# Kernel tuning notes

Measured on AMD Instinct MI355X. Metric: run time of the kernel, lower is better.

Reference implementation:

```python
import math
import jax, jax.numpy as jnp
from jax import lax

D_MODEL = 2048
BATCH = 16
SEQ = 2048
DEPTH = 2

CHUNK = 64
EPS = 1e-6
NEG_INF = -1e30
ROPE_THETA = 500000.0

N_HEADS_A = 8
HEAD_DIM = 128
ROT_DIM = HEAD_DIM // 4
N_IDX_HEADS = 8
IDX_DIM = 64
IDX_ROT_DIM = IDX_DIM // 4
TOPK_MAX = 256
Q_BLOCK = 128
WIDTH_A = N_HEADS_A * HEAD_DIM

WIDTH_B = D_MODEL // 4
SSM_GROUP = 16
N_SSM_GROUPS = WIDTH_B // SSM_GROUP
SSM_STATE = 64

WIDTH_C = D_MODEL // 4
POOL_WINDOWS = (2, 4, 8, 16)
POOL_GROUP = WIDTH_C // 4

N_BRANCH = 3

D_FF = 5504
CONV_WIDTH = 3

Q_W = WIDTH_A
K_W = HEAD_DIM
V_W = HEAD_DIM
QI_W = N_IDX_HEADS * IDX_DIM
KI_W = IDX_DIM
WI_W = N_IDX_HEADS
U_W = WIDTH_B
P_W = WIDTH_C
IN_SPLITS = (Q_W, Q_W + K_W, Q_W + K_W + V_W, Q_W + K_W + V_W + QI_W,
             Q_W + K_W + V_W + QI_W + KI_W, Q_W + K_W + V_W + QI_W + KI_W + WI_W,
             Q_W + K_W + V_W + QI_W + KI_W + WI_W + U_W)
D_IN = Q_W + K_W + V_W + QI_W + KI_W + WI_W + U_W + P_W


def rms_norm(x, g):
    xf = x.astype(jnp.float32)
    y = xf * lax.rsqrt(jnp.mean(xf * xf, axis=-1, keepdims=True) + EPS)
    return (y * g.astype(jnp.float32)).astype(x.dtype)


def partial_rope(x, pos, rot_dim):
    half = rot_dim // 2
    inv_freq = ROPE_THETA ** (-jnp.arange(half, dtype=jnp.float32) * (2.0 / rot_dim))
    ang = pos.astype(jnp.float32)[..., None] * inv_freq
    cos = jnp.cos(ang)[:, :, None, :]
    sin = jnp.sin(ang)[:, :, None, :]
    xf = x.astype(jnp.float32)
    x1 = xf[..., :half]
    x2 = xf[..., half:rot_dim]
    out = jnp.concatenate([x1 * cos - x2 * sin, x2 * cos + x1 * sin, xf[..., rot_dim:]], axis=-1)
    return out.astype(x.dtype)


def dsa_attention(q, k, v, qi, ki, wi, n_topk):
    B, L, H, dh = q.shape
    nb = L // Q_BLOCK
    key_pos = jnp.arange(L)
    kf = k.astype(jnp.float32)
    vf = v.astype(jnp.float32)
    kif = ki.astype(jnp.float32)

    def block(args):
        bi, qb, qib, wib = args
        qpos = bi * Q_BLOCK + jnp.arange(Q_BLOCK)
        limit = (qpos // CHUNK + 1) * CHUNK
        admissible = key_pos[None, :] < limit[:, None]
        s = jnp.einsum('bqhd,bsd->bqhs', qib.astype(jnp.float32), kif) * (IDX_DIM ** -0.5)
        idx_score = jnp.einsum('bqhs,bqh->bqs', jax.nn.relu(s), wib.astype(jnp.float32))
        idx_score = jnp.where(admissible[None], idx_score, NEG_INF)
        top_val, top_idx = lax.top_k(idx_score, n_topk)
        valid = top_val > NEG_INF * 0.5
        kg = jax.vmap(lambda kk, ii: kk[ii])(kf, top_idx)
        vg = jax.vmap(lambda vv, ii: vv[ii])(vf, top_idx)
        logits = jnp.einsum('bqhd,bqkd->bqhk', qb.astype(jnp.float32), kg) * (dh ** -0.5)
        logits = jnp.where(valid[:, :, None, :], logits, NEG_INF)
        probs = jax.nn.softmax(logits, axis=-1)
        o = jnp.einsum('bqhk,bqkd->bqhd', probs, vg)
        return o.astype(q.dtype)

    qs = q.reshape(B, nb, Q_BLOCK, H, dh).transpose(1, 0, 2, 3, 4)
    qis = qi.reshape(B, nb, Q_BLOCK, N_IDX_HEADS, IDX_DIM).transpose(1, 0, 2, 3, 4)
    wis = wi.reshape(B, nb, Q_BLOCK, N_IDX_HEADS).transpose(1, 0, 2, 3)
    out = lax.map(block, (jnp.arange(nb), qs, qis, wis))
    return out.transpose(1, 0, 2, 3, 4).reshape(B, L, H * dh)


def s5_mixer(u, a_re, a_im, b_re, b_im, c_re, c_im, d_skip, log_dt, w_glu):
    B, L, _ = u.shape
    G, P, I = N_SSM_GROUPS, SSM_STATE, SSM_GROUP
    f32 = jnp.float32
    uf = u.astype(f32).reshape(B, L, G, I)
    lam = lax.complex(a_re.astype(f32), a_im.astype(f32))
    dt = jnp.exp(log_dt.astype(f32))[:, None]
    lam_bar = jnp.exp(lam * dt)
    b_bar = ((lam_bar - 1.0) / lam)[..., None] * lax.complex(b_re.astype(f32), b_im.astype(f32))
    bu = jnp.einsum('gpi,blgi->blgp', b_bar, uf.astype(jnp.complex64))
    a_elems = jnp.broadcast_to(lam_bar, (1, L, G, P))

    def combine(left, right):
        a_l, b_l = left
        a_r, b_r = right
        return a_r * a_l, a_r * b_l + b_r

    _, states = lax.associative_scan(combine, (a_elems, bu), axis=1)
    c_t = lax.complex(c_re.astype(f32), c_im.astype(f32))
    y = jnp.einsum('gip,blgp->blgi', c_t, states).real + d_skip.astype(f32).reshape(G, I) * uf
    y = jax.nn.gelu(y.reshape(B, L, WIDTH_B))
    y = y * jax.nn.sigmoid(y @ w_glu.astype(f32))
    return y.astype(u.dtype)


def pool_mixer(p, w_pool, pool_scale):
    B, L, _ = p.shape
    pf = p.astype(jnp.float32)
    cs = jnp.pad(jnp.cumsum(pf, axis=1), ((0, 0), (1, 0), (0, 0)))
    t1 = jnp.arange(1, L + 1, dtype=jnp.float32)
    outs = []
    for g, w in enumerate(POOL_WINDOWS):
        sl = slice(g * POOL_GROUP, (g + 1) * POOL_GROUP)
        upper = cs[:, 1:, sl]
        lower = jnp.pad(cs[:, :L + 1 - w, sl], ((0, 0), (w - 1, 0), (0, 0)))
        mean = (upper - lower) / jnp.minimum(t1, float(w))[None, :, None]
        outs.append(mean - pf[:, :, sl])
    pooled = jnp.stack(outs, axis=2)
    y = jnp.einsum('blgi,gio->blgo', pooled, w_pool.astype(jnp.float32)).reshape(B, L, WIDTH_C)
    return (y * pool_scale.astype(jnp.float32)).astype(p.dtype)


def hybrid_mixer(h, positions, n_topk, w_in, g_q, g_k, a_re, a_im, b_re, b_im, c_re, c_im,
                 d_skip, log_dt, w_glu, w_pool, pool_scale, p_a, p_b, p_c, w_gate, b_gate, w_out):
    B, L, _ = h.shape
    proj = h @ w_in
    q, k, v, qi, ki, wi, u, p = jnp.split(proj, IN_SPLITS, axis=-1)
    q = partial_rope(rms_norm(q.reshape(B, L, N_HEADS_A, HEAD_DIM), g_q), positions, ROT_DIM)
    k = partial_rope(rms_norm(k, g_k)[:, :, None, :], positions, ROT_DIM)[:, :, 0]
    qi = partial_rope(qi.reshape(B, L, N_IDX_HEADS, IDX_DIM), positions, IDX_ROT_DIM)
    ki = partial_rope(ki[:, :, None, :], positions, IDX_ROT_DIM)[:, :, 0]
    o_a = dsa_attention(q, k, v, qi, ki, wi * (N_IDX_HEADS ** -0.5), n_topk)
    o_b = s5_mixer(u, a_re, a_im, b_re, b_im, c_re, c_im, d_skip, log_dt, w_glu)
    o_c = pool_mixer(p, w_pool, pool_scale)
    merged = jax.nn.sigmoid(h @ w_gate[0] + b_gate[0]) * (o_a @ p_a)
    merged = merged + jax.nn.sigmoid(h @ w_gate[1] + b_gate[1]) * (o_b @ p_b)
    merged = merged + jax.nn.sigmoid(h @ w_gate[2] + b_gate[2]) * (o_c @ p_c)
    return merged @ w_out


def conv_ffn(h, w_up, conv_w, conv_b, w_down):
    L = h.shape[1]
    a, b = jnp.split(h @ w_up, 2, axis=-1)
    a_pad = jnp.pad(a, ((0, 0), (CONV_WIDTH - 1, 0), (0, 0)))
    a_conv = conv_b + a_pad[:, 0:L] * conv_w[0]
    for j in range(1, CONV_WIDTH):
        a_conv = a_conv + a_pad[:, j:j + L] * conv_w[j]
    return (jax.nn.silu(a_conv) * b) @ w_down


def setup_inputs(seed: int = 0) -> dict:
    key = jax.random.key(seed)
    ks = jax.random.split(key, 40)
    f32 = jnp.float32
    G, P, I = N_SSM_GROUPS, SSM_STATE, SSM_GROUP

    def nrm(k, shape, scale):
        return jax.random.normal(k, shape, f32) * scale

    x = nrm(ks[0], (BATCH, SEQ, D_MODEL), 1.0)
    c = nrm(ks[1], (BATCH, D_MODEL), 1.0)
    offsets = jax.random.randint(ks[2], (BATCH, 1), 0, 64) * CHUNK
    positions = (offsets + jnp.arange(SEQ, dtype=jnp.int32)[None, :]).astype(jnp.int32)
    return {
        "x": x,
        "c": c,
        "positions": positions,
        "w_ada": nrm(ks[3], (DEPTH, D_MODEL, 6 * D_MODEL), 0.5 * D_MODEL ** -0.5),
        "b_ada": nrm(ks[4], (DEPTH, 6 * D_MODEL), 0.02),
        "g_norm1": 1.0 + nrm(ks[5], (DEPTH, D_MODEL), 0.02),
        "g_norm2": 1.0 + nrm(ks[6], (DEPTH, D_MODEL), 0.02),
        "w_in": nrm(ks[7], (DEPTH, D_MODEL, D_IN), D_MODEL ** -0.5),
        "g_q": 1.0 + nrm(ks[8], (DEPTH, HEAD_DIM), 0.02),
        "g_k": 1.0 + nrm(ks[9], (DEPTH, HEAD_DIM), 0.02),
        "a_re": -0.5 * (1.0 + nrm(ks[10], (DEPTH, G, P), 0.01)),
        "a_im": math.pi * jnp.arange(P, dtype=f32)[None, None, :] + nrm(ks[11], (DEPTH, G, P), 0.01),
        "b_re": nrm(ks[12], (DEPTH, G, P, I), (2.0 * I) ** -0.5),
        "b_im": nrm(ks[13], (DEPTH, G, P, I), (2.0 * I) ** -0.5),
        "c_re": nrm(ks[14], (DEPTH, G, I, P), (2.0 * P) ** -0.5),
        "c_im": nrm(ks[15], (DEPTH, G, I, P), (2.0 * P) ** -0.5),
        "d_skip": nrm(ks[16], (DEPTH, WIDTH_B), 1.0),
        "log_dt": jax.random.uniform(ks[17], (DEPTH, G), f32, math.log(1e-3), math.log(1e-1)),
        "w_glu": nrm(ks[18], (DEPTH, WIDTH_B, WIDTH_B), WIDTH_B ** -0.5),
        "w_pool": nrm(ks[19], (DEPTH, 4, POOL_GROUP, POOL_GROUP), POOL_GROUP ** -0.5),
        "pool_scale": 1.0 + nrm(ks[20], (DEPTH, WIDTH_C), 0.02),
        "p_a": nrm(ks[21], (DEPTH, WIDTH_A, D_MODEL), WIDTH_A ** -0.5),
        "p_b": nrm(ks[22], (DEPTH, WIDTH_B, D_MODEL), WIDTH_B ** -0.5),
        "p_c": nrm(ks[23], (DEPTH, WIDTH_C, D_MODEL), WIDTH_C ** -0.5),
        "w_gate": nrm(ks[24], (DEPTH, N_BRANCH, D_MODEL, D_MODEL), D_MODEL ** -0.5),
        "b_gate": nrm(ks[25], (DEPTH, N_BRANCH, D_MODEL), 0.02),
        "w_out": nrm(ks[26], (DEPTH, D_MODEL, D_MODEL), D_MODEL ** -0.5),
        "w_up": nrm(ks[27], (DEPTH, D_MODEL, 2 * D_FF), D_MODEL ** -0.5),
        "conv_w": nrm(ks[28], (DEPTH, CONV_WIDTH, D_FF), CONV_WIDTH ** -0.5),
        "conv_b": nrm(ks[29], (DEPTH, D_FF), 0.02),
        "w_down": nrm(ks[30], (DEPTH, D_FF, D_MODEL), D_FF ** -0.5),
    }


def reference(x, c, positions, w_ada, b_ada, g_norm1, g_norm2, w_in, g_q, g_k, a_re, a_im,
              b_re, b_im, c_re, c_im, d_skip, log_dt, w_glu, w_pool, pool_scale, p_a, p_b, p_c,
              w_gate, b_gate, w_out, w_up, conv_w, conv_b, w_down):
    L = x.shape[1]
    n_topk = min(TOPK_MAX, L // 4)
    c_act = jax.nn.silu(c)
    for l in range(DEPTH):
        mod = c_act @ w_ada[l] + b_ada[l]
        sh1, sc1, gt1, sh2, sc2, gt2 = [m[:, None, :] for m in jnp.split(mod, 6, axis=-1)]
        h = rms_norm(x, g_norm1[l]) * (1.0 + sc1) + sh1
        mix = hybrid_mixer(h, positions, n_topk, w_in[l], g_q[l], g_k[l], a_re[l], a_im[l],
                           b_re[l], b_im[l], c_re[l], c_im[l], d_skip[l], log_dt[l], w_glu[l],
                           w_pool[l], pool_scale[l], p_a[l], p_b[l], p_c[l], w_gate[l],
                           b_gate[l], w_out[l])
        x = x + gt1 * mix
        h = rms_norm(x, g_norm2[l]) * (1.0 + sc2) + sh2
        x = x + gt2 * conv_ffn(h, w_up[l], conv_w[l], conv_b[l], w_down[l])
    return x
```

## Files before the change

### kernel.hip

```cpp
#include <hip/hip_runtime.h>
#include <hip/hip_cooperative_groups.h>
#include <cstdio>
#include <cstdint>
namespace cg = cooperative_groups;

#ifndef MK_PER_PHASE
#define MK_PER_PHASE 0
#endif

typedef unsigned short bf16_t;
typedef short bf16x8 __attribute__((ext_vector_type(8)));
typedef float f32x4 __attribute__((ext_vector_type(4)));
typedef float f32x2 __attribute__((ext_vector_type(2)));
typedef float f32x16 __attribute__((ext_vector_type(16)));
typedef unsigned u32x4 __attribute__((ext_vector_type(4)));
typedef unsigned u32x2 __attribute__((ext_vector_type(2)));
#define LAS __attribute__((address_space(3)))

constexpr int BATCH = 16, SEQ = 2048, DM = 2048, MROWS = BATCH * SEQ, DIN = 2888, DFF = 5504;
constexpr int N1 = 9216;
constexpr float EPS = 1e-6f;
constexpr int NPHASE = 21;

constexpr size_t MiB = 1u << 20;
// ... 147 lines not shown
            return;
        }
        if (pn >= 12) {
            const int c0 = (pn - 12) * 256 + 64 * wc;
            f32x4 bz[2][2];
#pragma unroll
            for (int bj = 0; bj < 2; ++bj) { bz[bj][0] = *(const f32x4*)(bgate + c0 + 32 * bj + 8 * fq); bz[bj][1] = *(const f32x4*)(bgate + c0 + 32 * bj + 8 * fq + 4); }
            unsigned char* gb = (unsigned char*)gates + c0;
#pragma unroll
            for (int ai = 0; ai < 2; ++ai)
#pragma unroll
                for (int m = 0; m < 4; ++m) {
#pragma unroll
                    for (int bj = 0; bj < 2; ++bj) { uint2 q; unsigned w[2];
#pragma unroll
                        for (int n = 0; n < 2; ++n) { unsigned t = 0u;
#pragma unroll
                            for (int e = 0; e < 4; ++e) t |= (unsigned)(sigmoidf_(acc[ai][bj][m][n][e] + bz[bj][n][e]) * 255.f + 0.5f) << (8 * e);
                            w[n] = t; }
                        q.x = w[0]; q.y = w[1];
                        *(LAS u32x2*)(sb + fr * 80 + 32 * bj + 8 * fq) = (u32x2){q.x, q.y}; }
                    LDS_FENCE();
                    { const int r = lane >> 2, sg = lane & 3; const u32x4 v = *(const LAS u32x4*)(sb + r * 80 + sg * 16);
                      *(u32x4*)(gb + (size_t)(rowb + ai * 128 + m * 16 + r) * 6144 + sg * 16) = v; }
                    LDS_FENCE();
                }
            return;
        }
        bf16_t* base; int ld;
        if (pn < 4) { base = ocat + pn * 256 + 64 * wc; ld = 2048; }
        else if (pn == 4) { base = (wc < 2 ? kn : vv) + 64 * (wc & 1); ld = 128; }
        else if (pn < 7) { base = qi + (pn - 5) * 256 + 64 * wc; ld = 512; }
        else if (pn == 7) { base = ki; ld = 64; }
        else if (pn < 10) { base = u + (pn - 8) * 256 + 64 * wc; ld = 512; }
        else { base = p + (pn - 10) * 256 + 64 * wc; ld = 512; }
#pragma unroll
        for (int ai = 0; ai < 2; ++ai)
#pragma unroll
            for (int m = 0; m < 4; ++m) {
#pragma unroll
                for (int bj = 0; bj < 2; ++bj) { const uint4 pk_ = pack8(acc[ai][bj][m][0], acc[ai][bj][m][1]); *(LAS u32x4*)(sb + fr * 144 + 64 * bj + 16 * fq) = (u32x4){pk_.x, pk_.y, pk_.z, pk_.w}; }
                LDS_FENCE();
#pragma unroll
                for (int h = 0; h < 2; ++h) { const int r = h * 8 + (lane >> 3), sg = lane & 7; const u32x4 v = *(const LAS u32x4*)(sb + r * 144 + sg * 16);
                    *(u32x4*)(base + (size_t)(rowb + ai * 128 + m * 16 + r) * ld + sg * 8) = v; }
                LDS_FENCE();
            }
    }
};
struct EpiGluPool {
    static constexpr bool PERM = true, SEG = false;
    const bf16_t* y; const float* scale; bf16_t* ocat;
    __device__ __forceinline__ void operator()(AccRef acc, const Unit& un, int wr, int wc, int fr, int fq) const {
        asm volatile("" : "+v"(fr), "+v"(fq));
        const int row0 = un.pm * 256 + wr * 64 + fr; const bool glu = un.pn < 2;
#pragma unroll
        for (int bj = 0; bj < 2; ++bj) { const int col = (un.pn & 1) * 256 + bj * 128 + wc * 32 + 8 * fq;
            f32x4 s0 = {0.f, 0.f, 0.f, 0.f}, s1 = {0.f, 0.f, 0.f, 0.f};
            if (!glu) { s0 = *(const f32x4*)(scale + col); s1 = *(const f32x4*)(scale + col + 4); }
#pragma unroll
            for (int ai = 0; ai < 2; ++ai) {
                uint4 yq[4];
                if (glu) {
#pragma unroll
                    for (int m = 0; m < 4; ++m) yq[m] = *(const uint4*)(y + (size_t)(row0 + ai * 128 + m * 16) * 512 + col); }
#pragma unroll
                for (int m = 0; m < 4; ++m) { const size_t row = (size_t)(row0 + ai * 128 + m * 16);
                    f32x4 v0 = acc[ai][bj][m][0], v1 = acc[ai][bj][m][1];
                    if (glu) { float yv[8]; unpack8(yq[m], yv);
#pragma unroll
                        for (int e = 0; e < 4; ++e) { v0[e] = yv[e] * sigmoidf_(v0[e]); v1[e] = yv[4 + e] * sigmoidf_(v1[e]); }
                        *(uint4*)(ocat + row * 2048 + 1024 + col) = pack8(v0, v1);
                    } else *(uint4*)(ocat + row * 2048 + 1536 + col) = pack8(v0 * s0, v1 * s1); } } }
    }
};
struct EpiMerge {
    static constexpr bool PERM = true, SEG = true;
    const bf16_t* gates; bf16_t* merged;
    __device__ __forceinline__ void flush(AccRef acc, const Unit& un, int seg, int wr, int wc, int fr, int fq) const {
        asm volatile("" : "+v"(fr), "+v"(fq));
        const int row0 = un.pm * 256 + wr * 64 + fr;
#pragma unroll
        for (int bj = 0; bj < 2; ++bj) { const int col = un.pn * 256 + bj * 128 + wc * 32 + 8 * fq;
#pragma unroll
            for (int ai = 0; ai < 2; ++ai) {
                uint2 gq[4]; uint4 pq[4];
#pragma unroll
                for (int m = 0; m < 4; ++m) { const size_t row = (size_t)(row0 + ai * 128 + m * 16);
                    gq[m] = *(const uint2*)((const unsigned char*)gates + row * 6144 + seg * 2048 + col);
                    if (seg > 0) pq[m] = *(const uint4*)(merged + row * 2048 + col); else pq[m] = make_uint4(0u, 0u, 0u, 0u); }
#pragma unroll
                for (int m = 0; m < 4; ++m) { const size_t row = (size_t)(row0 + ai * 128 + m * 16);
                    float gv[8], pv[8]; unpack8(pq[m], pv);
#pragma unroll
                    for (int e = 0; e < 4; ++e) { gv[e] = (float)((gq[m].x >> (8 * e)) & 0xffu) * (1.f / 255.f); gv[4 + e] = (float)((gq[m].y >> (8 * e)) & 0xffu) * (1.f / 255.f); }
                    f32x4 v0 = acc[ai][bj][m][0], v1 = acc[ai][bj][m][1];
#pragma unroll
                    for (int e = 0; e < 4; ++e) { v0[e] = pv[e] + gv[e] * v0[e]; v1[e] = pv[4 + e] + gv[4 + e] * v1[e]; }
                    *(uint4*)(merged + row * 2048 + col) = pack8(v0, v1); } } }
    }
};
struct EpiRes {
    static constexpr bool PERM = false, SEG = false;
    const float* xin; float* out; const float* gt;
    __device__ __forceinline__ void operator()(AccRef acc, const Unit& un, int wr, int wc, int fr, int fq) const {
        asm volatile("" : "+v"(fr), "+v"(fq));
        const int row0 = un.pm * 256 + wr * 64 + fr; const float* g = gt + (size_t)(un.pm >> 3) * 12288;
#pragma unroll
        for (int bj = 0; bj < 2; ++bj) { const int col = un.pn * 256 + bj * 128 + wc * 32 + 4 * fq;
            f32x4 gv[2], xv[2][2][4];
#pragma unroll
            for (int n = 0; n < 2; ++n) gv[n] = *(const f32x4*)(g + col + 16 * n);
#pragma unroll
            for (int n = 0; n < 2; ++n)
#pragma unroll
                for (int ai = 0; ai < 2; ++ai)
#pragma unroll
                    for (int m = 0; m < 4; ++m) xv[n][ai][m] = *(const f32x4*)(xin + (size_t)(row0 + ai * 128 + m * 16) * 2048 + col + 16 * n);
#pragma unroll
            for (int n = 0; n < 2; ++n)
#pragma unroll
                for (int ai = 0; ai < 2; ++ai)
#pragma unroll
                    for (int m = 0; m < 4; ++m) *(f32x4*)(out + (size_t)(row0 + ai * 128 + m * 16) * 2048 + col + 16 * n) = xv[n][ai][m] + gv[n] * acc[ai][bj][m][n]; }
    }
};
struct EpiUp {
    static constexpr bool PERM = true, SEG = false;
    bf16_t* act; float* SA; float* SB; const float* cw; const float* cb; LAS unsigned char* stg;
    __device__ __forceinline__ void operator()(AccRef acc, const Unit& un, int wr, int wc, int fr, int fq) const {
        asm volatile("" : "+v"(fr), "+v"(fq));
        const int lg = fq << 4, lane = lg | fr;
        const int src1 = lg | ((fr + 15) & 15), src2 = lg | ((fr + 14) & 15);
        const int ch0 = un.pn * 128 + wc * 32 + 8 * fq;
        LAS unsigned char* sb = stg + (wr * 4 + wc) * 2304;
        f32x4 w0[2], w1[2], w2[2], bb[2];
#pragma unroll
        for (int n = 0; n < 2; ++n) { w0[n] = *(const f32x4*)(cw + ch0 + 4 * n); w1[n] = *(const f32x4*)(cw + DFF + ch0 + 4 * n); w2[n] = *(const f32x4*)(cw + 2 * DFF + ch0 + 4 * n); bb[n] = *(const f32x4*)(cb + ch0 + 4 * n); }
#pragma unroll
        for (int ai = 0; ai < 2; ++ai) {
            const int rowb = un.pm * 256 + ai * 128 + wr * 64; const int blk = rowb >> 6;
#pragma unroll
            for (int m = 0; m < 4; ++m) {
                f32x4 res[2];
#pragma unroll
                for (int n = 0; n < 2; ++n)
#pragma unroll
                    for (int e = 0; e < 4; ++e) {
                        const float cur = acc[ai][0][m][n][e];
                        const float prv = (m > 0) ? acc[ai][0][m > 0 ? m - 1 : 0][n][e] : 0.f;
                        const float p1 = __shfl((fr + 1 >= 16) ? prv : cur, src1);
                        const float p2 = __shfl((fr + 2 >= 16) ? prv : cur, src2);
                        const float cv = bb[n][e] + w0[n][e] * p2 + w1[n][e] * p1 + w2[n][e] * cur;
                        res[n][e] = siluf_(cv) * acc[ai][1][m][n][e];
                    }
                if (m == 0 && fr < 2) {
                    float* sa = SA + ((size_t)(blk * 4 + 2 + fr)) * DFF + ch0; float* sbp = SB + ((size_t)(blk * 2 + fr)) * DFF + ch0;
                    *(f32x4*)sa = acc[ai][0][0][0]; *(f32x4*)(sa + 4) = acc[ai][0][0][1];
                    *(f32x4*)sbp = acc[ai][1][0][0]; *(f32x4*)(sbp + 4) = acc[ai][1][0][1];
                }
                if (m == 3 && fr >= 14) { float* sa = SA + ((size_t)(blk * 4 + (fr - 14))) * DFF + ch0; *(f32x4*)sa = acc[ai][0][3][0]; *(f32x4*)(sa + 4) = acc[ai][0][3][1]; }
                { const uint4 pk_ = pack8(res[0], res[1]); *(LAS u32x4*)(sb + fr * 80 + 16 * fq) = (u32x4){pk_.x, pk_.y, pk_.z, pk_.w}; }
                LDS_FENCE();
                { const int r = lane >> 2, sg = lane & 3; const u32x4 v = *(const LAS u32x4*)(sb + r * 80 + sg * 16);
                  if (!(m == 0 && r < 2)) *(u32x4*)(act + (size_t)(rowb + m * 16 + r) * DFF + un.pn * 128 + wc * 32 + sg * 8) = v; }
                LDS_FENCE();
            }
        }
    }
};

struct Args { const float* in[31]; float* out; unsigned char* ws; int ph_lo, ph_hi; };
enum { I_X = 0, I_C, I_POS, I_WADA, I_BADA, I_GN1, I_GN2, I_WIN, I_GQ, I_GK, I_ARE, I_AIM, I_BRE, I_BIM, I_CRE, I_CIM, I_DSKIP, I_LOGDT, I_WGLU, I_WPOOL, I_PSCALE, I_PA, I_PB, I_PC, I_WGATE, I_BGATE, I_WOUT, I_WUP, I_CONVW, I_CONVB, I_WDOWN };

__device__ __forceinline__ float wave_sum(float v) {
#pragma unroll
    for (int o = 32; o > 0; o >>= 1) v += __shfl_xor(v, o);
    return v;
// ... 283 lines not shown

__device__ __forceinline__ unsigned sortkey(float x) { const unsigned u = __float_as_uint(x); return (u & 0x80000000u) ? ~u : (u | 0x80000000u); }
__device__ __forceinline__ void dsa_unit(const Args& a, int b, int tq, unsigned char* lds, const int WV, bf16_t* obase, const int ostride, const int parts) {
    const int TI = fresh_tid(WV);
    int tid = TI;
    int lane = tid & 63; const int wave = WV;
    float* sc = (float*)lds;
    unsigned short* sel = (unsigned short*)(lds + 131072);
    float* wis = (float*)(lds + 131072 + 8192);
    bf16_t* ocat = (bf16_t*)(a.ws + WS_OCAT); const bf16_t* Kn = (const bf16_t*)(a.ws + WS_KN); const bf16_t* V = (const bf16_t*)(a.ws + WS_V);
    const bf16_t* QI = (const bf16_t*)(a.ws + WS_QI); const bf16_t* KI = (const bf16_t*)(a.ws + WS_KI); const float* WI = (const float*)(a.ws + WS_WI);
    const int t0 = tq * 16, row0 = b * 2048 + t0, limit = ((t0 >> 6) + 1) << 6, nkt = limit >> 5, nsel = limit < 256 ? limit : 256;
    __syncthreads();
    if (tid < 128) wis[tid] = WI[(size_t)row0 * 8 + tid];
    __syncthreads();
    if (parts & 1)
    {
        const int g = lane >> 5, c32 = lane & 31;
        bf16x8 Af[4][4];
#pragma unroll
        for (int rb = 0; rb < 4; ++rb) { const int R = rb * 32 + c32; const bf16_t* qp = QI + (size_t)(row0 + (R >> 3)) * 512 + (R & 7) * 64 + g * 8;
#pragma unroll
            for (int s = 0; s < 4; ++s) Af[rb][s] = *(const bf16x8*)(qp + s * 16); }
        bf16x8 Bn[4];
        { const bf16_t* kp0 = KI + (size_t)(b * 2048 + wave * 32 + c32) * 64 + g * 8;
#pragma unroll
            for (int s = 0; s < 4; ++s) Bn[s] = *(const bf16x8*)(kp0 + s * 16); }
#pragma unroll 1
        for (int kt = wave; kt < nkt; kt += 8) {
            bf16x8 Bf[4];
#pragma unroll
            for (int s = 0; s < 4; ++s) Bf[s] = Bn[s];
            if (kt + 8 < nkt) { const bf16_t* kp = KI + (size_t)(b * 2048 + (kt + 8) * 32 + c32) * 64 + g * 8;
#pragma unroll
                for (int s = 0; s < 4; ++s) Bn[s] = *(const bf16x8*)(kp + s * 16); }
#pragma unroll
            for (int rb = 0; rb < 4; ++rb) {
                f32x16 acc;
#pragma unroll
                for (int i = 0; i < 16; ++i) acc[i] = 0.f;
#pragma unroll
                for (int s = 0; s < 4; ++s) acc = __builtin_amdgcn_mfma_f32_32x32x16_bf16(Af[rb][s], Bf[s], acc, 0, 0, 0);
#pragma unroll
                for (int j = 0; j < 4; ++j) { const int q = rb * 4 + j; const f32x4 w4 = *(const f32x4*)(wis + q * 8 + 4 * g);
                    float sp = fmaxf(acc[4 * j], 0.f) * w4[0] + fmaxf(acc[4 * j + 1], 0.f) * w4[1] + fmaxf(acc[4 * j + 2], 0.f) * w4[2] + fmaxf(acc[4 * j + 3], 0.f) * w4[3];
                    sp += __shfl_xor(sp, 32);
                    if (g == 0) sc[q * 2048 + kt * 32 + c32] = sp; }
            }
        }
    }
    __syncthreads();
    lane = fresh_tid(WV) & 63;
    const unsigned long long ltmask = (1ull << lane) - 1ull;
    for (int qq = 0; qq < 2; ++qq) {
        const int q = wave * 2 + qq; unsigned short* sq = sel + q * 256;
        if (limit <= 256 || !(parts & 2)) { for (int j = lane; j < nsel; j += 64) sq[j] = (unsigned short)j; }
        else {
            unsigned key[32];
#pragma unroll
            for (int j = 0; j < 32; ++j) { const int idx = j * 64 + lane; key[j] = (idx < limit) ? sortkey(sc[q * 2048 + idx]) : 0u; }
            unsigned T = 0u;
            for (int bit = 31; bit >= 0; --bit) { const unsigned cand = T | (1u << bit); int cnt = 0;
#pragma unroll
                for (int j = 0; j < 32; ++j) cnt += __popcll(__ballot(key[j] >= cand));
                if (cnt >= 256) { T = cand; if (cnt == 256) break; } }
            int cgt = 0;
#pragma unroll
            for (int j = 0; j < 32; ++j) cgt += __popcll(__ballot(key[j] > T));
            const int need = 256 - cgt; int ob = 0, tb = 0;
#pragma unroll
            for (int j = 0; j < 32; ++j) { const bool gt = key[j] > T, eq = key[j] == T; const unsigned long long me = __ballot(eq);
                const int pe = tb + __popcll(me & ltmask); const bool take = gt || (eq && pe < need); const unsigned long long mt = __ballot(take);
                if (take) sq[ob + __popcll(mt & ltmask)] = (unsigned short)(j * 64 + lane);
                ob += __popcll(mt); tb += __popcll(me); }
        }
    }
    __syncthreads();
    lane = fresh_tid(WV) & 63;
    float* Pw = (float*)lds + wave * 2048;
    const int g4 = lane >> 4, hh = lane & 15;
#pragma unroll 1
    for (int qq = 0; qq < 2; ++qq) {
        const int q = wave * 2 + qq; const size_t row = (size_t)(row0 + q); const unsigned short* sq = sel + q * 256;
        if (parts & 4) {
        bf16x8 Qf[4];
#pragma unroll
        for (int s = 0; s < 4; ++s) Qf[s] = *(const bf16x8*)(ocat + row * 2048 + (hh & 7) * 128 + g4 * 8 + s * 32);
        float lg[16][4];
#pragma unroll
        for (int kg = 0; kg < 4; ++kg) {
            if (kg * 64 < nsel) {
                bf16x8 kf[4][4];
#pragma unroll
                for (int k4 = 0; k4 < 4; ++k4) { const int idx = sq[(kg * 4 + k4) * 16 + hh]; const bf16_t* kp = Kn + (size_t)(b * 2048 + idx) * 128 + g4 * 8;
#pragma unroll
                    for (int s = 0; s < 4; ++s) kf[k4][s] = *(const bf16x8*)(kp + s * 32); }
#pragma unroll
                for (int k4 = 0; k4 < 4; ++k4) { f32x4 c = {0.f, 0.f, 0.f, 0.f};
#pragma unroll
                    for (int s = 0; s < 4; ++s) c = __builtin_amdgcn_mfma_f32_16x16x32_bf16(kf[k4][s], Qf[s], c, 0, 0, 0);
#pragma unroll
                    for (int r = 0; r < 4; ++r) lg[kg * 4 + k4][r] = c[r] * 0.08838834764831845f; }
            } else {
#pragma unroll
                for (int k4 = 0; k4 < 4; ++k4)
#pragma unroll
                    for (int r = 0; r < 4; ++r) lg[kg * 4 + k4][r] = -1e30f;
            }
        }
        float mx = -1e30f;
#pragma unroll
        for (int kb = 0; kb < 16; ++kb)
#pragma unroll
            for (int r = 0; r < 4; ++r) mx = fmaxf(mx, lg[kb][r]);
        mx = fmaxf(mx, __shfl_xor(mx, 16)); mx = fmaxf(mx, __shfl_xor(mx, 32));
        float sum = 0.f;
#pragma unroll
        for (int kb = 0; kb < 16; ++kb)
#pragma unroll
            for (int r = 0; r < 4; ++r) { const float e = (kb * 16 < nsel) ? __expf(lg[kb][r] - mx) : 0.f; lg[kb][r] = e; sum += e; }
        sum += __shfl_xor(sum, 16); sum += __shfl_xor(sum, 32);
        const float inv = 1.f / sum;
        if (hh < 8) {
#pragma unroll
            for (int kb = 0; kb < 16; ++kb)
                if (kb * 16 < nsel) {
#pragma unroll
                    for (int r = 0; r < 4; ++r) Pw[(kb * 16 + g4 * 4 + r) * 8 + hh] = lg[kb][r] * inv; }
        }
        }
        LDS_FENCE();
        if (!(parts & 8)) continue;
        float o[8][8];
#pragma unroll
        for (int h = 0; h < 8; ++h)
#pragma unroll
            for (int d = 0; d < 8; ++d) o[h][d] = 0.f;
        const bf16_t* Vb = V + (size_t)b * 2048 * 128 + hh * 8;
        uint4 vq[8], vn[8];
#pragma unroll
        for (int jj = 0; jj < 8; ++jj) { const int idx = sq[jj * 4 + g4]; vq[jj] = *(const uint4*)(Vb + (size_t)idx * 128); }
#pragma unroll 1
        for (int j0 = 0; j0 < nsel; j0 += 32) {
            if (j0 + 32 < nsel) {
#pragma unroll
                for (int jj = 0; jj < 8; ++jj) { const int idx = sq[j0 + 32 + jj * 4 + g4]; vn[jj] = *(const uint4*)(Vb + (size_t)idx * 128); }
            }
#pragma unroll
            for (int jj = 0; jj < 8; ++jj) { const int slot = j0 + jj * 4 + g4;
                const f32x4 pa = *(const f32x4*)(Pw + slot * 8), pb = *(const f32x4*)(Pw + slot * 8 + 4);
                float v[8]; unpack8(vq[jj], v);
#pragma unroll
                for (int h = 0; h < 4; ++h)
#pragma unroll
                    for (int d = 0; d < 8; ++d) { o[h][d] = fmaf(pa[h], v[d], o[h][d]); o[4 + h][d] = fmaf(pb[h], v[d], o[4 + h][d]); } }
#pragma unroll
            for (int jj = 0; jj < 8; ++jj) vq[jj] = vn[jj];
        }
        { const bool b4 = (lane & 16) != 0, b5 = (lane & 32) != 0;
            float kp[4][8];
#pragma unroll
            for (int i = 0; i < 4; ++i)
#pragma unroll
                for (int d = 0; d < 8; ++d) { const float snd = b4 ? o[i][d] : o[4 + i][d]; const float rcv = __shfl_xor(snd, 16); kp[i][d] = (b4 ? o[4 + i][d] : o[i][d]) + rcv; }
#pragma unroll
            for (int i = 0; i < 2; ++i) { float fin[8];
#pragma unroll
                for (int d = 0; d < 8; ++d) { const float snd = b5 ? kp[i][d] : kp[2 + i][d]; const float rcv = __shfl_xor(snd, 32); fin[d] = (b5 ? kp[2 + i][d] : kp[i][d]) + rcv; }
                const int head = (b4 ? 4 : 0) + (b5 ? 2 : 0) + i;
                uint4 ov; ov.x = pk2(fin[0], fin[1]); ov.y = pk2(fin[2], fin[3]); ov.z = pk2(fin[4], fin[5]); ov.w = pk2(fin[6], fin[7]);
                *(uint4*)(obase + row * ostride + head * 128 + hh * 8) = ov; }
        }
        LDS_FENCE();
    }
}

__device__ __forceinline__ void phase_fix(const Args& a, int l, const int WV) {
    const int TI = fresh_tid(WV);
    const float* SA = (const float*)(a.ws + WS_SA); const float* SB = (const float*)(a.ws + WS_SB); bf16_t* act = (bf16_t*)(a.ws + WS_R2);
    const float* cw = a.in[I_CONVW] + (size_t)l * 3 * DFF; const float* cb = a.in[I_CONVB] + (size_t)l * DFF;
    const int total = 512 * 2 * DFF;
    for (int i = blockIdx.x * 512 + TI; i < total; i += gridDim.x * 512) {
        const int ch = i % DFF, rb = i / DFF, rr = rb & 1, blk = rb >> 1, r = blk * 64 + rr, t = r & 2047;
        const float a0 = SA[((size_t)blk * 4 + 2 + rr) * DFF + ch];
        float am1, am2;
        if (rr == 0) { am1 = (t >= 1) ? SA[((size_t)(blk - 1) * 4 + 1) * DFF + ch] : 0.f; am2 = (t >= 2) ? SA[((size_t)(blk - 1) * 4 + 0) * DFF + ch] : 0.f; }
        else { am1 = SA[((size_t)blk * 4 + 2) * DFF + ch]; am2 = (t >= 2) ? SA[((size_t)(blk - 1) * 4 + 1) * DFF + ch] : 0.f; }
        const float cv = cb[ch] + cw[ch] * am2 + cw[DFF + ch] * am1 + cw[2 * DFF + ch] * a0;
        act[(size_t)r * DFF + ch] = (bf16_t)f2bf(siluf_(cv) * SB[((size_t)blk * 2 + rr) * DFF + ch]);
    }
}

__device__ __forceinline__ void run_phase(const Args& a, int ph, unsigned char* lds, const int WV, const bool dummy) {
    unsigned char* ws = a.ws;
    LAS unsigned char* ldsl = (LAS unsigned char*)lds;
    const int G = gridDim.x, bx = blockIdx.x;
#ifndef DBG_NOADA
    if (ph == 0) { phase_ada(a, lds, WV); return; }
#else
    if (ph == 0) return;
#endif
    const int l = (ph - 1) / 10, sp = (ph - 1) % 10;
    const float* modl = (const float*)(ws + WS_MOD) + (size_t)l * 16 * 12288;
    const float* xin = (l == 0) ? a.in[I_X] : a.out;
#ifdef DBG_SP
    if (sp != DBG_SP) return;
#endif
    switch (sp) {
    case 0: phase_cvt(a, l, lds, WV); phase_norm(xin, a.in[I_GN1] + l * DM, modl, 0, 2048, (bf16_t*)(ws + WS_R1), WV); break;
    case 1: {
        pg8::Gemm g{(const bf16_t*)(ws + WS_R1), (const bf16_t*)(ws + W_1CAT), MROWS, N1, DM, DM, DM, 1 << 30, 0}; pg8::StaticOrder S; S.init(MROWS, N1, G, bx);
        Epi1 E{(bf16_t*)(ws + WS_OCAT), (bf16_t*)(ws + WS_KN), (bf16_t*)(ws + WS_V), (bf16_t*)(ws + WS_QI), (bf16_t*)(ws + WS_KI), (bf16_t*)(ws + WS_U), (bf16_t*)(ws + WS_P), (bf16_t*)(ws + WS_R2),
               (float*)(ws + WS_WI), a.in[I_BGATE] + (size_t)l * 3 * DM, ldsl + 131072};
        pg8::gemm_phase<Epi1, pg8::StaticOrder>(ldsl, g, S, E, WV); } break;
    case 2:
        if (!dummy) phase_post(a, l, lds, WV);
        __syncthreads();
        for (int u = bx; u < 512; u += G) s5_unit(a, l, u >> 5, u & 31, lds, WV);
        for (int u = bx; u < 512; u += G) pool_unit(a, u >> 5, u & 31, lds, WV);
        break;
    case 3: {
#ifndef DBG_NO_DSA
#ifdef DSA_PROBE
        for (int rep = 0; rep < 2; ++rep) { const bool dm = (rep == 0); const int parts = dm ? (DSA_PROBE) : 15;
#else
        { const bool dm = dummy; const int parts = 15;
#endif
            for (int u = bx; u < 2048; u += G) { const int w = u & 255, i = u >> 8, b = w & 15, s = w >> 4; const int tq = (i & 1) ? (i * 16 + 15 - s) : (i * 16 + s);
                dsa_unit(a, b, tq, lds, WV, dm ? (bf16_t*)(ws + WS_R1 + 64 * MiB) : (bf16_t*)(ws + WS_OCAT), dm ? 1024 : 2048, parts); }
        }
        __syncthreads();
#endif
#ifndef DBG_DSA_ONLY
        { pg8::Gemm g{(const bf16_t*)(ws + WS_Y), (const bf16_t*)(ws + W_GLU), MROWS, 1024, 512, 512, 512, 2, WS_POOLED - WS_Y}; pg8::StaticOrder S; S.init(MROWS, 1024, G, bx);
          EpiGluPool E{(const bf16_t*)(ws + WS_Y), a.in[I_PSCALE] + l * 512, (bf16_t*)(ws + WS_OCAT)}; pg8::gemm_phase<EpiGluPool, pg8::StaticOrder>(ldsl, g, S, E, WV); }
#endif
        } break;
    case 4: {
        pg8::Gemm g{(const bf16_t*)(ws + WS_OCAT), (const bf16_t*)(ws + W_P), MROWS, DM, DM, DM, DM, 1 << 30, 0}; pg8::StaticOrder S; S.init(MROWS, DM, G, bx);
        EpiMerge E{(const bf16_t*)(ws + WS_R2), (bf16_t*)(ws + WS_R1)}; pg8::gemm_phase<EpiMerge, pg8::StaticOrder>(ldsl, g, S, E, WV); } break;
    case 5: {
        pg8::Gemm g{(const bf16_t*)(ws + WS_R1), (const bf16_t*)(ws + W_OUT), MROWS, DM, DM, DM, DM, 1 << 30, 0}; pg8::StaticOrder S; S.init(MROWS, DM, G, bx);
        EpiRes E{xin, dummy ? (float*)(ws + WS_OCAT) : a.out, modl + 4096}; pg8::gemm_phase<EpiRes, pg8::StaticOrder>(ldsl, g, S, E, WV); } break;
    case 6: phase_norm(a.out, a.in[I_GN2] + l * DM, modl, 6144, 8192, (bf16_t*)(ws + WS_R1), WV); break;
    case 7: {
        pg8::Gemm g{(const bf16_t*)(ws + WS_R1), (const bf16_t*)(ws + W_UP), MROWS, 2 * DFF, DM, DM, DM, 1 << 30, 0}; pg8::StaticOrder S; S.init(MROWS, 2 * DFF, G, bx);
        EpiUp E{(bf16_t*)(ws + WS_R2), (float*)(ws + WS_SA), (float*)(ws + WS_SB), a.in[I_CONVW] + (size_t)l * 3 * DFF, a.in[I_CONVB] + (size_t)l * DFF, ldsl + 131072};
        pg8::gemm_phase<EpiUp, pg8::StaticOrder>(ldsl, g, S, E, WV); } break;
    case 8: phase_fix(a, l, WV); break;
    case 9: {
        pg8::Gemm g{(const bf16_t*)(ws + WS_R2), (const bf16_t*)(ws + W_DOWN), MROWS, DM, DFF, DFF, DFF, 1 << 30, 0}; pg8::StaticOrder S; S.init(MROWS, DM, G, bx);
        EpiRes E{a.out, dummy ? (float*)(ws + WS_OCAT) : a.out, modl + 10240}; pg8::gemm_phase<EpiRes, pg8::StaticOrder>(ldsl, g, S, E, WV); } break;
    }
}

__device__ __forceinline__ void grid_bar(unsigned* ctr, unsigned target, int wave_id) {
    asm volatile("s_waitcnt vmcnt(0) lgkmcnt(0)" ::: "memory");
    __syncthreads();
    if (wave_id == 0) {
        const int l = (int)__builtin_amdgcn_mbcnt_hi(~0u, __builtin_amdgcn_mbcnt_lo(~0u, 0u));
        if (l == 0) {
            __builtin_amdgcn_fence(__ATOMIC_RELEASE, "agent");
            asm volatile("s_waitcnt vmcnt(0)" ::: "memory");
            (void)__hip_atomic_fetch_add(ctr, 1u, __ATOMIC_RELAXED, __HIP_MEMORY_SCOPE_AGENT);
            unsigned sp = 0u;
            while (__hip_atomic_load(ctr, __ATOMIC_RELAXED, __HIP_MEMORY_SCOPE_AGENT) < target) { __builtin_amdgcn_s_sleep(1); if (++sp > (1u << 22)) break; }
            __builtin_amdgcn_fence(__ATOMIC_ACQUIRE, "agent");
            asm volatile("s_waitcnt vmcnt(0)" ::: "memory");
        }
    }
    __syncthreads();
}

__global__ void __launch_bounds__(512, 2) mega_fwd(Args a) {
    extern __shared__ __attribute__((aligned(16))) unsigned char lds[];
    cg::grid_group grid = cg::this_grid();
    const int wave_id = __builtin_amdgcn_readfirstlane((int)(threadIdx.x >> 6));
    const int ph_lo = a.ph_lo, ph_hi = a.ph_hi;
    unsigned nbar = 0u;
    for (int ph = ph_lo; ph < ph_hi; ++ph) {
        const __attribute__((address_space(4))) Args* kp = (const __attribute__((address_space(4))) Args*)__builtin_amdgcn_kernarg_segment_ptr();
        asm volatile("" : "+s"(kp));
        Args la;
#pragma unroll
        for (int i = 0; i < 31; ++i) la.in[i] = (const float*)(const __attribute__((address_space(1))) float*)kp->in[i];
        la.ws = (unsigned char*)(__attribute__((address_space(1))) unsigned char*)kp->ws;
        la.out = (float*)(__attribute__((address_space(1))) float*)kp->out;
        la.ph_lo = ph_lo; la.ph_hi = ph_hi;
#ifdef REP_MASK
        if (ph > 0 && ((REP_MASK >> ((ph - 1) % 10)) & 1)) { run_phase(la, ph, lds, wave_id, true); grid.sync(); }
#endif
        run_phase(la, ph, lds, wave_id, false);
        if (ph + 1 < ph_hi) {
            if (ph == ph_lo) grid.sync();
            else { ++nbar; grid_bar((unsigned*)la.ws, nbar * gridDim.x, wave_id); }
        }
    }
}

extern "C" void kernel_launch(void* const* d_in, const int* in_sizes, int n_in, void* d_out, int out_size, void* d_ws, size_t ws_size, hipStream_t stream) {
    static int grid = 0;
    if (grid == 0) {
        int dev = 0, cus = 0, per_cu = 0;
        if (n_in != 31 || ws_size < WS_END) { fprintf(stderr, "kernel_launch: unexpected n_in %d / ws %zu\n", n_in, ws_size); grid = -1; return; }
        hipGetDevice(&dev); hipDeviceGetAttribute(&cus, hipDeviceAttributeMultiprocessorCount, dev);
        if (hipFuncSetAttribute((const void*)mega_fwd, hipFuncAttributeMaxDynamicSharedMemorySize, LDS_BYTES) != hipSuccess) { fprintf(stderr, "kernel_launch: hipFuncSetAttribute failed\n"); grid = -1; return; }
        if (hipOccupancyMaxActiveBlocksPerMultiprocessor(&per_cu, (const void*)mega_fwd, 512, LDS_BYTES) != hipSuccess || per_cu < 1) { fprintf(stderr, "kernel_launch: occupancy query says %d blocks/CU\n", per_cu); per_cu = 1; }
        (void)hipGetLastError();
        grid = cus > 0 ? cus : 256;
    }
    if (grid < 0) return;
    if (hipMemsetAsync(d_ws, 0, 256, stream) != hipSuccess) { fprintf(stderr, "kernel_launch: memset of the barrier word failed\n"); return; }
    Args a{};
    for (int i = 0; i < 31; ++i) a.in[i] = (const float*)d_in[i];
    a.out = (float*)d_out; a.ws = (unsigned char*)d_ws;
#if MK_PER_PHASE
    for (int ph = 0; ph < NPHASE; ++ph) {
        a.ph_lo = ph; a.ph_hi = ph + 1;
        void* args[] = {&a};
        hipError_t e = hipLaunchCooperativeKernel((const void*)mega_fwd, dim3(grid), dim3(512), args, LDS_BYTES, stream);
        if (e != hipSuccess) { fprintf(stderr, "kernel_launch: launch of phase %d failed: %s\n", ph, hipGetErrorString(e)); break; }
    }
#else
    a.ph_lo = 0; a.ph_hi = NPHASE;
    void* args[] = {&a};
    hipError_t e = hipLaunchCooperativeKernel((const void*)mega_fwd, dim3(grid), dim3(512), args, LDS_BYTES, stream);
    if (e != hipSuccess) fprintf(stderr, "kernel_launch: cooperative launch failed: %s (grid %d)\n", hipGetErrorString(e), grid);
#endif
}
```

Measured before the change: 11.00 ms.

## Use hierarchical per-XCD grid barrier, MFMA-based PV in sparse attention, hoist gate loads

The grid barrier becomes two-level. Blocks first count arrivals per XCD (read from the XCC_ID hardware register), and only the last arriver on each XCD touches a global top-level counter. This reduces atomic contention on a single word. Separately, the sparse-attention P·V product is moved from scalar FMAs on fp32 probabilities in LDS to bf16 MFMA: V tiles are staged in LDS and output rows written through LDS. The merge epilogue also issues all gate loads up front. Risks include bf16 rounding of the probabilities, a barrier that depends on XCC_ID and on counts set at startup, and the removal of the parts-mask gating.

```diff
diff --git a/kernel.hip b/kernel.hip
--- a/kernel.hip
+++ b/kernel.hip
@@ -253,18 +253,21 @@
         const int row0 = un.pm * 256 + wr * 64 + fr;
 #pragma unroll
         for (int bj = 0; bj < 2; ++bj) { const int col = un.pn * 256 + bj * 128 + wc * 32 + 8 * fq;
+            uint2 gq[2][4];
+#pragma unroll
+            for (int ai = 0; ai < 2; ++ai)
+#pragma unroll
+                for (int m = 0; m < 4; ++m) gq[ai][m] = *(const uint2*)((const unsigned char*)gates + (size_t)(row0 + ai * 128 + m * 16) * 6144 + seg * 2048 + col);
 #pragma unroll
             for (int ai = 0; ai < 2; ++ai) {
-                uint2 gq[4]; uint4 pq[4];
-#pragma unroll
-                for (int m = 0; m < 4; ++m) { const size_t row = (size_t)(row0 + ai * 128 + m * 16);
-                    gq[m] = *(const uint2*)((const unsigned char*)gates + row * 6144 + seg * 2048 + col);
-                    if (seg > 0) pq[m] = *(const uint4*)(merged + row * 2048 + col); else pq[m] = make_uint4(0u, 0u, 0u, 0u); }
+                uint4 pq[4];
+#pragma unroll
+                for (int m = 0; m < 4; ++m) { if (seg > 0) pq[m] = *(const uint4*)(merged + (size_t)(row0 + ai * 128 + m * 16) * 2048 + col); else pq[m] = make_uint4(0u, 0u, 0u, 0u); }
 #pragma unroll
                 for (int m = 0; m < 4; ++m) { const size_t row = (size_t)(row0 + ai * 128 + m * 16);
                     float gv[8], pv[8]; unpack8(pq[m], pv);
 #pragma unroll
-                    for (int e = 0; e < 4; ++e) { gv[e] = (float)((gq[m].x >> (8 * e)) & 0xffu) * (1.f / 255.f); gv[4 + e] = (float)((gq[m].y >> (8 * e)) & 0xffu) * (1.f / 255.f); }
+                    for (int e = 0; e < 4; ++e) { gv[e] = (float)((gq[ai][m].x >> (8 * e)) & 0xffu) * (1.f / 255.f); gv[4 + e] = (float)((gq[ai][m].y >> (8 * e)) & 0xffu) * (1.f / 255.f); }
                     f32x4 v0 = acc[ai][bj][m][0], v1 = acc[ai][bj][m][1];
 #pragma unroll
                     for (int e = 0; e < 4; ++e) { v0[e] = pv[e] + gv[e] * v0[e]; v1[e] = pv[4 + e] + gv[4 + e] * v1[e]; }
@@ -714,7 +717,6 @@
 #pragma unroll 1
     for (int qq = 0; qq < 2; ++qq) {
         const int q = wave * 2 + qq; const size_t row = (size_t)(row0 + q); const unsigned short* sq = sel + q * 256;
-        if (parts & 4) {
         bf16x8 Qf[4];
 #pragma unroll
         for (int s = 0; s < 4; ++s) Qf[s] = *(const bf16x8*)(ocat + row * 2048 + (hh & 7) * 128 + g4 * 8 + s * 32);
@@ -753,56 +755,45 @@
             for (int r = 0; r < 4; ++r) { const float e = (kb * 16 < nsel) ? __expf(lg[kb][r] - mx) : 0.f; lg[kb][r] = e; sum += e; }
         sum += __shfl_xor(sum, 16); sum += __shfl_xor(sum, 32);
         const float inv = 1.f / sum;
-        if (hh < 8) {
-#pragma unroll
-            for (int kb = 0; kb < 16; ++kb)
-                if (kb * 16 < nsel) {
-#pragma unroll
-                    for (int r = 0; r < 4; ++r) Pw[(kb * 16 + g4 * 4 + r) * 8 + hh] = lg[kb][r] * inv; }
-        }
+        bf16x8 Pa[8];
+#pragma unroll
+        for (int ks = 0; ks < 8; ++ks) {
+            const unsigned a0 = pk2(lg[2 * ks][0] * inv, lg[2 * ks][1] * inv), a1 = pk2(lg[2 * ks][2] * inv, lg[2 * ks][3] * inv);
+            const unsigned a2 = pk2(lg[2 * ks + 1][0] * inv, lg[2 * ks + 1][1] * inv), a3 = pk2(lg[2 * ks + 1][2] * inv, lg[2 * ks + 1][3] * inv);
+            const u32x4 t_ = {a0, a1, a2, a3}; Pa[ks] = __builtin_bit_cast(bf16x8, t_); }
+        bf16_t* Vs = (bf16_t*)(lds + wave * 10752);
+        bf16_t* Os = Vs + 32 * 136;
+        f32x4 oacc[8];
+#pragma unroll
+        for (int nb = 0; nb < 8; ++nb) oacc[nb] = (f32x4){0.f, 0.f, 0.f, 0.f};
+        const bf16_t* Vb = V + (size_t)b * 2048 * 128 + hh * 8;
+        u32x4 vq[8], vn[8];
+#pragma unroll
+        for (int jj = 0; jj < 8; ++jj) vn[jj] = (u32x4){0u, 0u, 0u, 0u};
+#pragma unroll
+        for (int jj = 0; jj < 8; ++jj) { const int idx = sq[jj * 4 + g4]; vq[jj] = *(const u32x4*)(Vb + (size_t)idx * 128); }
+#define PV_BATCH(bt) do { if ((bt) * 32 < nsel) { \
+            if (((bt) + 1) * 32 < nsel) { _Pragma("unroll") for (int jj = 0; jj < 8; ++jj) { const int idx = sq[((bt) + 1) * 32 + jj * 4 + g4]; vn[jj] = *(const u32x4*)(Vb + (size_t)idx * 128); } } \
+            _Pragma("unroll") for (int jj = 0; jj < 8; ++jj) *(u32x4*)(Vs + (jj * 4 + g4) * 136 + hh * 8) = vq[jj]; \
+            LDS_FENCE(); \
+            _Pragma("unroll") for (int nb = 0; nb < 8; ++nb) { const bf16_t* vp = Vs + (4 * g4) * 136 + nb * 16 + hh; \
+                const unsigned w0_ = (unsigned)vp[0 * 136] | ((unsigned)vp[1 * 136] << 16), w1_ = (unsigned)vp[2 * 136] | ((unsigned)vp[3 * 136] << 16); \
+                const unsigned w2_ = (unsigned)vp[16 * 136] | ((unsigned)vp[17 * 136] << 16), w3_ = (unsigned)vp[18 * 136] | ((unsigned)vp[19 * 136] << 16); \
+                const u32x4 t_ = {w0_, w1_, w2_, w3_}; \
+                oacc[nb] = __builtin_amdgcn_mfma_f32_16x16x32_bf16(Pa[(bt)], __builtin_bit_cast(bf16x8, t_), oacc[nb], 0, 0, 0); } \
+            LDS_FENCE(); \
+            _Pragma("unroll") for (int jj = 0; jj < 8; ++jj) vq[jj] = vn[jj]; } } while (0)
+        PV_BATCH(0); PV_BATCH(1); PV_BATCH(2); PV_BATCH(3); PV_BATCH(4); PV_BATCH(5); PV_BATCH(6); PV_BATCH(7);
+#undef PV_BATCH
+        if (g4 < 2) {
+#pragma unroll
+            for (int nb = 0; nb < 8; ++nb)
+#pragma unroll
+                for (int r = 0; r < 4; ++r) Os[(g4 * 4 + r) * 128 + nb * 16 + hh] = (bf16_t)f2bf(oacc[nb][r]);
         }
         LDS_FENCE();
-        if (!(parts & 8)) continue;
-        float o[8][8];
-#pragma unroll
-        for (int h = 0; h < 8; ++h)
-#pragma unroll
-            for (int d = 0; d < 8; ++d) o[h][d] = 0.f;
-        const bf16_t* Vb = V + (size_t)b * 2048 * 128 + hh * 8;
-        uint4 vq[8], vn[8];
-#pragma unroll
-        for (int jj = 0; jj < 8; ++jj) { const int idx = sq[jj * 4 + g4]; vq[jj] = *(const uint4*)(Vb + (size_t)idx * 128); }
-#pragma unroll 1
-        for (int j0 = 0; j0 < nsel; j0 += 32) {
-            if (j0 + 32 < nsel) {
-#pragma unroll
-                for (int jj = 0; jj < 8; ++jj) { const int idx = sq[j0 + 32 + jj * 4 + g4]; vn[jj] = *(const uint4*)(Vb + (size_t)idx * 128); }
-            }
-#pragma unroll
-            for (int jj = 0; jj < 8; ++jj) { const int slot = j0 + jj * 4 + g4;
-                const f32x4 pa = *(const f32x4*)(Pw + slot * 8), pb = *(const f32x4*)(Pw + slot * 8 + 4);
-                float v[8]; unpack8(vq[jj], v);
-#pragma unroll
-                for (int h = 0; h < 4; ++h)
-#pragma unroll
-                    for (int d = 0; d < 8; ++d) { o[h][d] = fmaf(pa[h], v[d], o[h][d]); o[4 + h][d] = fmaf(pb[h], v[d], o[4 + h][d]); } }
-#pragma unroll
-            for (int jj = 0; jj < 8; ++jj) vq[jj] = vn[jj];
-        }
-        { const bool b4 = (lane & 16) != 0, b5 = (lane & 32) != 0;
-            float kp[4][8];
-#pragma unroll
-            for (int i = 0; i < 4; ++i)
-#pragma unroll
-                for (int d = 0; d < 8; ++d) { const float snd = b4 ? o[i][d] : o[4 + i][d]; const float rcv = __shfl_xor(snd, 16); kp[i][d] = (b4 ? o[4 + i][d] : o[i][d]) + rcv; }
-#pragma unroll
-            for (int i = 0; i < 2; ++i) { float fin[8];
-#pragma unroll
-                for (int d = 0; d < 8; ++d) { const float snd = b5 ? kp[i][d] : kp[2 + i][d]; const float rcv = __shfl_xor(snd, 32); fin[d] = (b5 ? kp[2 + i][d] : kp[i][d]) + rcv; }
-                const int head = (b4 ? 4 : 0) + (b5 ? 2 : 0) + i;
-                uint4 ov; ov.x = pk2(fin[0], fin[1]); ov.y = pk2(fin[2], fin[3]); ov.z = pk2(fin[4], fin[5]); ov.w = pk2(fin[6], fin[7]);
-                *(uint4*)(obase + row * ostride + head * 128 + hh * 8) = ov; }
-        }
+#pragma unroll
+        for (int h = 0; h < 2; ++h) { const uint4 ov = *(const uint4*)(Os + h * 512 + lane * 8); *(uint4*)(obase + row * ostride + h * 512 + lane * 8) = ov; }
         LDS_FENCE();
     }
 }
@@ -886,19 +877,50 @@
     }
 }
 
-__device__ __forceinline__ void grid_bar(unsigned* ctr, unsigned target, int wave_id) {
+#define XB_XCNT(j)  (256  + 64 * (j))
+#define XB_XSUB(j)  (1280 + 64 * (j))
+#define XB_XGEN(j)  (2304 + 64 * (j))
+#define XB_TOP      3328
+#define XB_TOPGEN   3392
+#define XB_WORDS    3456
+__device__ __forceinline__ unsigned xb_ld(unsigned* p)              { return __hip_atomic_load(p, __ATOMIC_RELAXED, __HIP_MEMORY_SCOPE_AGENT); }
+__device__ __forceinline__ unsigned xb_add(unsigned* p, unsigned v) { return __hip_atomic_fetch_add(p, v, __ATOMIC_RELAXED, __HIP_MEMORY_SCOPE_AGENT); }
+__device__ __forceinline__ unsigned xb_xcc_id() { return (unsigned)__builtin_amdgcn_s_getreg((3 << 11) | 20) & 0xFu; }
+#define XB_SPIN(cond) do { unsigned _sp = 0; while (cond) { __builtin_amdgcn_s_sleep(1); if (++_sp > (1u << 22)) break; } } while (0)
+__device__ __forceinline__ void grid_bar(unsigned* bar, volatile LAS unsigned* st, int wave_id) {
     asm volatile("s_waitcnt vmcnt(0) lgkmcnt(0)" ::: "memory");
     __syncthreads();
     if (wave_id == 0) {
         const int l = (int)__builtin_amdgcn_mbcnt_hi(~0u, __builtin_amdgcn_mbcnt_lo(~0u, 0u));
         if (l == 0) {
-            __builtin_amdgcn_fence(__ATOMIC_RELEASE, "agent");
-            asm volatile("s_waitcnt vmcnt(0)" ::: "memory");
-            (void)__hip_atomic_fetch_add(ctr, 1u, __ATOMIC_RELAXED, __HIP_MEMORY_SCOPE_AGENT);
-            unsigned sp = 0u;
-            while (__hip_atomic_load(ctr, __ATOMIC_RELAXED, __HIP_MEMORY_SCOPE_AGENT) < target) { __builtin_amdgcn_s_sleep(1); if (++sp > (1u << 22)) break; }
-            __builtin_amdgcn_fence(__ATOMIC_ACQUIRE, "agent");
-            asm volatile("s_waitcnt vmcnt(0)" ::: "memory");
+            const unsigned x = xb_xcc_id();
+            unsigned nloc = st[0], nx = st[1];
+            if (nloc == 0u) {
+                const unsigned G = gridDim.x; unsigned sum, cnt, mine, sp = 0u;
+                for (;;) { sum = 0u; cnt = 0u; mine = 0u;
+#pragma unroll
+                    for (unsigned j = 0; j < 16; ++j) { const unsigned c = xb_ld(&bar[XB_XCNT(j)]); sum += c; cnt += (c > 0u) ? 1u : 0u; mine = (j == x) ? c : mine; }
+                    if (sum == G) break;
+                    __builtin_amdgcn_s_sleep(1); if (++sp > (1u << 22)) break; }
+                nloc = mine > 0u ? mine : 1u; nx = cnt > 0u ? cnt : 1u; st[0] = nloc; st[1] = nx;
+            }
+            const unsigned old = xb_add(&bar[XB_XSUB(x)], 1u);
+            const unsigned gen = old / nloc;
+            if (old + 1u == (gen + 1u) * nloc) {
+                __builtin_amdgcn_fence(__ATOMIC_RELEASE, "agent");
+                asm volatile("s_waitcnt vmcnt(0)" ::: "memory");
+                const unsigned og = xb_add(&bar[XB_TOP], 1u);
+                const unsigned tg = og / nx;
+                if (og + 1u == (tg + 1u) * nx) xb_add(&bar[XB_TOPGEN], 1u);
+                else XB_SPIN(xb_ld(&bar[XB_TOPGEN]) == tg);
+                __builtin_amdgcn_fence(__ATOMIC_ACQUIRE, "agent");
+                xb_add(&bar[XB_XGEN(x)], 1u);
+                asm volatile("s_waitcnt vmcnt(0)" ::: "memory");
+            } else {
+                XB_SPIN(xb_ld(&bar[XB_XGEN(x)]) == gen);
+                __builtin_amdgcn_fence(__ATOMIC_ACQUIRE, "agent");
+                asm volatile("s_waitcnt vmcnt(0)" ::: "memory");
+            }
         }
     }
     __syncthreads();
@@ -909,7 +931,9 @@
     cg::grid_group grid = cg::this_grid();
     const int wave_id = __builtin_amdgcn_readfirstlane((int)(threadIdx.x >> 6));
     const int ph_lo = a.ph_lo, ph_hi = a.ph_hi;
-    unsigned nbar = 0u;
+    volatile LAS unsigned* xst = (volatile LAS unsigned*)((LAS unsigned char*)lds + 150016);
+    if (threadIdx.x == 0) { xst[0] = 0u; xst[1] = 0u; (void)xb_add((unsigned*)(__attribute__((address_space(1))) unsigned*)a.ws + XB_XCNT(xb_xcc_id()), 1u); }
+    __syncthreads();
     for (int ph = ph_lo; ph < ph_hi; ++ph) {
         const __attribute__((address_space(4))) Args* kp = (const __attribute__((address_space(4))) Args*)__builtin_amdgcn_kernarg_segment_ptr();
         asm volatile("" : "+s"(kp));
@@ -925,7 +949,7 @@
         run_phase(la, ph, lds, wave_id, false);
         if (ph + 1 < ph_hi) {
             if (ph == ph_lo) grid.sync();
-            else { ++nbar; grid_bar((unsigned*)la.ws, nbar * gridDim.x, wave_id); }
+            else grid_bar((unsigned*)la.ws, xst, wave_id);
         }
     }
 }
@@ -942,7 +966,7 @@
         grid = cus > 0 ? cus : 256;
     }
     if (grid < 0) return;
-    if (hipMemsetAsync(d_ws, 0, 256, stream) != hipSuccess) { fprintf(stderr, "kernel_launch: memset of the barrier word failed\n"); return; }
+    if (hipMemsetAsync(d_ws, 0, 16384, stream) != hipSuccess) { fprintf(stderr, "kernel_launch: memset of the barrier word failed\n"); return; }
     Args a{};
     for (int i = 0; i < 31; ++i) a.in[i] = (const float*)d_in[i];
     a.out = (float*)d_out; a.ws = (unsigned char*)d_ws;
```

Measured after the change: 10.77 ms. 1.02x faster.
